# Kernel optimization log

Measured on AMD Instinct MI355X. Metric: run time of the kernel, lower is better.

Reference implementation:

```python
import jax
import jax.numpy as jnp
from jax import lax
import numpy as np

D_MODEL = 1024
BATCH = 8
SEQ = 8192
DEPTH = 2

GLA_HEADS = 4
GLA_DK = 64
GLA_DV = 128
GLA_GATE_RANK = 16
GLA_GATE_TEMP = 16.0
GLA_CHUNK = 64
NSA_HEADS = 8
NSA_KV_GROUPS = 2
NSA_HPG = NSA_HEADS // NSA_KV_GROUPS
NSA_DH = 64
NSA_CMP_BLOCK = 32
NSA_CMP_STRIDE = 16
NSA_CMP_HIDDEN = 128
NSA_SEL_BLOCK = 64
NSA_TOPN = 16
NSA_WINDOW = 512
NSA_QBLOCK = 128
NSA_BRANCHES = 3
SGU_WIDTH = 2 * D_MODEL
SGU_GROUPS = 8
SGU_CHUNK = 128
FFN_HIDDEN = 4 * D_MODEL
NORM_EPS = 1e-6
NEG_BIG = -1e30
POS_BIG = 1e30

EVEN_PROJ_SIZES = (GLA_HEADS * GLA_DK, GLA_HEADS * GLA_DK, GLA_HEADS * GLA_DV, GLA_GATE_RANK, GLA_HEADS * GLA_DV, NSA_HEADS * NSA_DH, NSA_KV_GROUPS * NSA_DH, NSA_KV_GROUPS * NSA_DH, NSA_KV_GROUPS * NSA_DH, NSA_KV_GROUPS * NSA_DH, NSA_KV_GROUPS * NSA_DH, NSA_KV_GROUPS * NSA_DH, NSA_HEADS * NSA_BRANCHES)
EVEN_PROJ_WIDTH = sum(EVEN_PROJ_SIZES)
EVEN_MIX_WIDTH = GLA_HEADS * GLA_DV + NSA_HEADS * NSA_DH


def _rms_norm(x, g):
    xf = x.astype(jnp.float32)
    y = xf * lax.rsqrt(jnp.mean(xf * xf, axis=-1, keepdims=True) + NORM_EPS)
    return (y * g).astype(x.dtype)


def _masked_softmax(s, mask):
    m = mask.astype(jnp.float32)
    s = jnp.where(mask, s, NEG_BIG)
    p = jnp.exp(s - jnp.max(s, axis=-1, keepdims=True)) * m
    return p / jnp.maximum(jnp.sum(p, axis=-1, keepdims=True), 1e-30)


def _squared_relu_mlp(x, w1, w2):
    h = jax.nn.relu(x @ w1)
    return (h * h) @ w2


def _gla(q, k, v, g_lr, r, w_gate, b_gate, norm_g):
    f32 = jnp.float32
    bsz, seq, _ = q.shape
    c = GLA_CHUNK
    nc = seq // c
    glog = jax.nn.log_sigmoid((g_lr @ w_gate + b_gate).astype(f32)) / GLA_GATE_TEMP

    def chunks(t, d):
        return t.astype(f32).reshape(bsz, nc, c, GLA_HEADS, d).transpose(0, 3, 1, 2, 4)

    qc = chunks(q, GLA_DK) * (GLA_DK ** -0.5)
    kc = chunks(k, GLA_DK)
    vc = chunks(v, GLA_DV)
    b = jnp.cumsum(chunks(glog, GLA_DK), axis=3)
    b_last = b[:, :, :, -1:, :]
    q_t = qc * jnp.exp(b)
    k_t = kc * jnp.exp(-b)
    k_end = kc * jnp.exp(b_last - b)
    causal = jnp.tril(jnp.ones((c, c), dtype=bool))
    a = jnp.where(causal, jnp.einsum('bhnid,bhnjd->bhnij', q_t, k_t), 0.0)
    o_intra = jnp.einsum('bhnij,bhnjv->bhniv', a, vc)
    ds = jnp.einsum('bhnjd,bhnjv->bhndv', k_end, vc)
    decay = jnp.exp(b_last[:, :, :, 0, :])

    def step(state, inp):
        dec, d = inp
        return dec[..., None] * state + d, state

    s0 = jnp.zeros((bsz, GLA_HEADS, GLA_DK, GLA_DV), f32)
    _, s_prev = lax.scan(step, s0, (jnp.moveaxis(decay, 2, 0), jnp.moveaxis(ds, 2, 0)))
    s_prev = jnp.moveaxis(s_prev, 0, 2)
    o = o_intra + jnp.einsum('bhnid,bhndv->bhniv', q_t, s_prev)
    o = o.transpose(0, 2, 3, 1, 4).reshape(bsz, seq, GLA_HEADS, GLA_DV)
    o = o * lax.rsqrt(jnp.mean(o * o, axis=-1, keepdims=True) + NORM_EPS) * norm_g
    o = o.reshape(bsz, seq, GLA_HEADS * GLA_DV) * jax.nn.silu(r.astype(f32))
    return o.astype(q.dtype)


def _nsa(q, kc, vc, ks, vs, kw, vw, gate_logits, cmp_pos, cmp_w1, cmp_w2):
    f32 = jnp.float32
    bsz, seq, _ = q.shape
    g_n, hpg, dh, qb_len, w = NSA_KV_GROUPS, NSA_HPG, NSA_DH, NSA_QBLOCK, NSA_WINDOW
    n_qb = seq // qb_len
    n_cmp = (seq - NSA_CMP_BLOCK) // NSA_CMP_STRIDE + 1
    n_sel = seq // NSA_SEL_BLOCK
    topn = min(NSA_TOPN, n_sel)
    scale = dh ** -0.5

    def kv_heads(t):
        return t.reshape(bsz, seq, g_n, dh)

    cmp_idx = jnp.arange(n_cmp)[:, None] * NSA_CMP_STRIDE + jnp.arange(NSA_CMP_BLOCK)[None, :]

    def compress(t, i):
        blocks = kv_heads(t)[:, cmp_idx] + cmp_pos[i][None, None, :, None, :]
        blocks = blocks.transpose(0, 3, 1, 2, 4).reshape(bsz, g_n, n_cmp, NSA_CMP_BLOCK * dh)
        return jax.nn.gelu(blocks @ cmp_w1[i]) @ cmp_w2[i]

    k_cmp = compress(kc, 0)
    v_cmp = compress(vc, 1)
    cmp_start = jnp.arange(n_cmp) * NSA_CMP_STRIDE
    cmp_end = cmp_start + NSA_CMP_BLOCK - 1
    sel_start = jnp.arange(n_sel) * NSA_SEL_BLOCK
    overlap = ((cmp_start[:, None] < sel_start[None, :] + NSA_SEL_BLOCK)
               & (cmp_start[:, None] + NSA_CMP_BLOCK > sel_start[None, :])).astype(f32)

    k_sel = kv_heads(ks).reshape(bsz, n_sel, NSA_SEL_BLOCK, g_n, dh).transpose(0, 3, 1, 2, 4)
    v_sel = kv_heads(vs).reshape(bsz, n_sel, NSA_SEL_BLOCK, g_n, dh).transpose(0, 3, 1, 2, 4)
    pad = ((0, 0), (0, 0), (w, 0), (0, 0))
    k_win = jnp.pad(kv_heads(kw).transpose(0, 2, 1, 3), pad)
    v_win = jnp.pad(kv_heads(vw).transpose(0, 2, 1, 3), pad)

    qb = (q * scale).reshape(bsz, n_qb, qb_len, g_n, hpg, dh).transpose(1, 0, 3, 4, 2, 5)
    gb = jax.nn.sigmoid(gate_logits.astype(f32)).reshape(bsz, n_qb, qb_len, g_n, hpg, NSA_BRANCHES)
    gb = gb.transpose(1, 0, 3, 4, 2, 5)
    b_ix = jnp.arange(bsz)[:, None, None, None]
    g_ix = jnp.arange(g_n)[None, :, None, None]
    within = jnp.arange(NSA_SEL_BLOCK)
    win_off = jnp.arange(qb_len + w)
    sel_j = jnp.arange(n_sel)

    def block(args):
        n, qn, gn = args
        t = n * qb_len + jnp.arange(qb_len)
        s_c = jnp.einsum('bghqd,bgcd->bghqc', qn, k_cmp).astype(f32)
        p_c = _masked_softmax(s_c, cmp_end[None, :] <= t[:, None])
        o_c = jnp.einsum('bghqc,bgcd->bghqd', p_c.astype(v_cmp.dtype), v_cmp)
        imp = jnp.einsum('bgqc,cj->bgqj', jnp.sum(p_c, axis=2), overlap)
        cur = t // NSA_SEL_BLOCK
        forced = (sel_j[None, :] == 0) | (sel_j[None, :] == cur[:, None]) | (sel_j[None, :] == cur[:, None] - 1)
        allowed = sel_start[None, :] <= t[:, None]
        score = jnp.where(forced, POS_BIG, jnp.where(allowed, imp, NEG_BIG))
        top_val, top_idx = lax.top_k(score, topn)
        blk_ok = top_val > 0.5 * NEG_BIG
        k_g = k_sel[b_ix, g_ix, top_idx]
        v_g = v_sel[b_ix, g_ix, top_idx]
        kpos = top_idx[..., None] * NSA_SEL_BLOCK + within
        ok = blk_ok[..., None] & (kpos <= t[None, None, :, None, None])
        s_s = jnp.einsum('bghqd,bgqnkd->bghqnk', qn, k_g).astype(f32)
        s_s = s_s.reshape(bsz, g_n, hpg, qb_len, topn * NSA_SEL_BLOCK)
        p_s = _masked_softmax(s_s, ok.reshape(bsz, g_n, 1, qb_len, topn * NSA_SEL_BLOCK))
        p_s = p_s.reshape(bsz, g_n, hpg, qb_len, topn, NSA_SEL_BLOCK).astype(v_g.dtype)
        o_s = jnp.einsum('bghqnk,bgqnkd->bghqd', p_s, v_g)
        k_w = lax.dynamic_slice_in_dim(k_win, n * qb_len, qb_len + w, axis=2)
        v_w = lax.dynamic_slice_in_dim(v_win, n * qb_len, qb_len + w, axis=2)
        kpos_w = n * qb_len - w + win_off
        ok_w = (kpos_w[None, :] >= 0) & (kpos_w[None, :] <= t[:, None]) & (kpos_w[None, :] > t[:, None] - w)
        s_w = jnp.einsum('bghqd,bgkd->bghqk', qn, k_w).astype(f32)
        p_w = _masked_softmax(s_w, ok_w)
        o_w = jnp.einsum('bghqk,bgkd->bghqd', p_w.astype(v_w.dtype), v_w)
        out = gn[..., 0:1] * o_c + gn[..., 1:2] * o_s + gn[..., 2:3] * o_w
        return out.astype(q.dtype)

    o = lax.map(block, (jnp.arange(n_qb), qb, gb))
    return o.transpose(1, 0, 4, 2, 3, 5).reshape(bsz, seq, NSA_HEADS * dh)


def _even_mixer(x, w_in, w_out, gla_w_gate, gla_b_gate, gla_norm, nsa_gate_b, nsa_cmp_pos, nsa_cmp_w1, nsa_cmp_w2):
    offsets = [int(o) for o in np.cumsum(EVEN_PROJ_SIZES)[:-1]]
    gq, gk, gv, glr, gr, nq, kc, vc, ks, vs, kw, vw, ng = jnp.split(x @ w_in, offsets, axis=-1)
    o_a = _gla(gq, gk, gv, glr, gr, gla_w_gate, gla_b_gate, gla_norm)
    o_b = _nsa(nq, kc, vc, ks, vs, kw, vw, ng + nsa_gate_b, nsa_cmp_pos, nsa_cmp_w1, nsa_cmp_w2)
    return jnp.concatenate([o_a, o_b], axis=-1) @ w_out


def _sgu_mixer(x, w_in, ln_g, ln_b, w_s, b_s, w_out):
    bsz, seq, _ = x.shape
    h = jax.nn.gelu(x @ w_in)
    u, v = jnp.split(h, 2, axis=-1)
    vf = v.astype(jnp.float32)
    mu = jnp.mean(vf, axis=-1, keepdims=True)
    var = jnp.mean((vf - mu) ** 2, axis=-1, keepdims=True)
    v = ((vf - mu) * lax.rsqrt(var + NORM_EPS) * ln_g + ln_b).astype(x.dtype)
    n_ch = seq // SGU_CHUNK
    v = v.reshape(bsz, n_ch, SGU_CHUNK, SGU_GROUPS, SGU_WIDTH // SGU_GROUPS)
    w_causal = jnp.where(jnp.tril(jnp.ones((SGU_CHUNK, SGU_CHUNK), dtype=bool)), w_s, 0.0)
    mixed = jnp.einsum('gts,bnsgc->bntgc', w_causal, v) + b_s.T[:, :, None]
    y = u * mixed.reshape(bsz, seq, SGU_WIDTH)
    return y @ w_out


def setup_inputs(seed: int = 0) -> dict:
    key = jax.random.key(seed)
    k = jax.random.split(key, 20)
    ne = (DEPTH + 1) // 2
    no = DEPTH // 2
    f32 = jnp.float32

    def normal(kk, shape):
        return jax.random.normal(kk, shape, f32)

    def dense(kk, shape, fan_in):
        return normal(kk, shape) * (fan_in ** -0.5)

    return {
        'x': normal(k[0], (BATCH, SEQ, D_MODEL)),
        'norm_g': 1.0 + 0.05 * normal(k[1], (DEPTH, 4, D_MODEL)),
        'ffn_w1': dense(k[2], (DEPTH, D_MODEL, FFN_HIDDEN), D_MODEL),
        'ffn_w2': dense(k[3], (DEPTH, FFN_HIDDEN, D_MODEL), FFN_HIDDEN),
        'e_w_in': dense(k[4], (ne, D_MODEL, EVEN_PROJ_WIDTH), D_MODEL),
        'e_w_out': dense(k[5], (ne, EVEN_MIX_WIDTH, D_MODEL), EVEN_MIX_WIDTH),
        'gla_w_gate': dense(k[6], (ne, GLA_GATE_RANK, GLA_HEADS * GLA_DK), GLA_GATE_RANK),
        'gla_b_gate': 0.1 * normal(k[7], (ne, GLA_HEADS * GLA_DK)),
        'gla_norm': 1.0 + 0.05 * normal(k[8], (ne, GLA_HEADS, GLA_DV)),
        'nsa_gate_b': 0.1 * normal(k[9], (ne, NSA_HEADS * NSA_BRANCHES)),
        'nsa_cmp_pos': 0.1 * normal(k[10], (ne, 2, NSA_CMP_BLOCK, NSA_DH)),
        'nsa_cmp_w1': dense(k[11], (ne, 2, NSA_CMP_BLOCK * NSA_DH, NSA_CMP_HIDDEN), NSA_CMP_BLOCK * NSA_DH),
        'nsa_cmp_w2': dense(k[12], (ne, 2, NSA_CMP_HIDDEN, NSA_DH), NSA_CMP_HIDDEN),
        'o_w_in': dense(k[13], (no, D_MODEL, 2 * SGU_WIDTH), D_MODEL),
        'o_ln_g': 1.0 + 0.05 * normal(k[14], (no, SGU_WIDTH)),
        'o_ln_b': 0.02 * normal(k[15], (no, SGU_WIDTH)),
        'o_w_s': dense(k[16], (no, SGU_GROUPS, SGU_CHUNK, SGU_CHUNK), SGU_CHUNK),
# ... rest of the reference not shown
```

## Files before the change

### kernel.hip

```cpp
#include <hip/hip_runtime.h>
#include <hip/hip_cooperative_groups.h>
#include <cstdio>
namespace cg = cooperative_groups;

#ifndef MEGA
#define MEGA 1
#endif

typedef unsigned short bf16_t;
typedef short bf16x8 __attribute__((ext_vector_type(8)));
typedef short s16x4 __attribute__((ext_vector_type(4)));
typedef float f32x16 __attribute__((ext_vector_type(16)));
typedef float f32v2 __attribute__((ext_vector_type(2)));
typedef __bf16 bf16v2 __attribute__((ext_vector_type(2)));
typedef unsigned u32x4 __attribute__((ext_vector_type(4)));
typedef unsigned u32x2 __attribute__((ext_vector_type(2)));
#define DI __device__ __forceinline__
DI int tid_opaque() { int t = threadIdx.x; asm volatile("" : "+v"(t)); return t; }
#define TIDX tid_opaque()

constexpr int T_TOK = 65536, SEQ = 8192, DM = 1024;
constexpr int PW = 3072;
constexpr int C_GQ = 0, C_GK = 256, C_GV = 512, C_GLR = 1024, C_GR = 1040, C_NQ = 1552, C_KC = 2064, C_VC = 2192,
              C_KS = 2320, C_VS = 2448, C_KW = 2576, C_VW = 2704, C_NG = 2832;
constexpr float EPS = 1e-6f;
constexpr int NTHR = 512, WPB = 8, LDS_BYTES = 131072 + 64;
constexpr size_t MiB = 1024ull * 1024ull;
constexpr size_t W_FFN1_0 = 0, W_FFN1_1 = 8 * MiB, W_FFN2_0 = 16 * MiB, W_FFN2_1 = 24 * MiB, W_EIN = 32 * MiB, W_EOUT = 38 * MiB,
                 W_OIN = 40 * MiB, W_OOUT = 48 * MiB, W_CW1 = 52 * MiB, W_CW2 = 53 * MiB, W_BIAS1 = 53 * MiB + 65536,
                 W_CNT = 53 * MiB + 131072;
constexpr size_t R1 = 64 * MiB, R2 = 576 * MiB, R3 = 704 * MiB, R4 = 832 * MiB, R5 = 960 * MiB;
constexpr size_t R_KCMP = R5, R_VCMPT = R5 + 1 * MiB, R_VST = R5 + 2 * MiB, R_VWT = R5 + 18 * MiB, R_DECAY = R5 + 34 * MiB;

struct Params {
  const float* x; const float* norm_g; const float* ffn_w1; const float* ffn_w2; const float* e_w_in; const float* e_w_out;
  const float* gla_w_gate; const float* gla_b_gate; const float* gla_norm; const float* nsa_gate_b; const float* cmp_pos;
  const float* cmp_w1; const float* cmp_w2; const float* o_w_in; const float* o_ln_g; const float* o_ln_b; const float* o_w_s;
  const float* o_b_s; const float* o_w_out;
  float* out; char* ws;
};

DI int crow(int r, int kb) { return (r & 3) + 8 * (r >> 2) + 4 * kb; }
DI f32x16 mfma(bf16x8 a, bf16x8 b, f32x16 c) { return __builtin_amdgcn_mfma_f32_32x32x16_bf16(a, b, c, 0, 0, 0); }
DI unsigned pk2(float a, float b) { f32v2 v = {a, b}; bf16v2 r = __builtin_convertvector(v, bf16v2); return __builtin_bit_cast(unsigned, r); }
DI bf16_t f2bf(float a) { return (bf16_t)(pk2(a, 0.f) & 0xffffu); }
DI float bf2f(bf16_t u) { return __uint_as_float(((unsigned)u) << 16); }
DI float bflo(unsigned u) { return __uint_as_float(u << 16); }
DI float bfhi(unsigned u) { return __uint_as_float(u & 0xffff0000u); }
DI bf16x8 pack8(float a0, float a1, float a2, float a3, float a4, float a5, float a6, float a7) {
  u32x4 p; p[0] = pk2(a0, a1); p[1] = pk2(a2, a3); p[2] = pk2(a4, a5); p[3] = pk2(a6, a7);
  return __builtin_bit_cast(bf16x8, p);
}
DI bf16x8 ld2x4(const bf16_t* p) {
  s16x4 lo = *(const s16x4*)p; s16x4 hi = *(const s16x4*)(p + 8);
  return __builtin_shufflevector(lo, hi, 0, 1, 2, 3, 4, 5, 6, 7);
}
DI float wave_sum(float v) {
#pragma unroll
  for (int o = 32; o > 0; o >>= 1) v += __shfl_xor(v, o);
  return v;
}
DI f32x16 zero16() { f32x16 z;
#pragma unroll
  for (int i = 0; i < 16; ++i) z[i] = 0.f; return z; }
DI float gelu_tanh(float x) { float u = 1.5957691216f * (x + 0.044715f * x * x * x); return x / (1.f + __expf(-u)); }
DI float sigmoidf_(float x) { return 1.f / (1.f + __expf(-x)); }

DI void conv_weight(const float* __restrict__ src, bf16_t* __restrict__ dst, int K, int N, int Npad) {
  const long total = (long)Npad * (K >> 3);
  const long stride = (long)gridDim.x * blockDim.x;
  for (long i = (long)blockIdx.x * blockDim.x + TIDX; i < total; i += stride) {
    const int n = (int)(i % Npad); const int k8 = (int)(i / Npad);
    float v[8];
#pragma unroll
    for (int j = 0; j < 8; ++j) v[j] = (n < N) ? src[(size_t)(k8 * 8 + j) * N + n] : 0.f;
    u32x4 o; o[0] = pk2(v[0], v[1]); o[1] = pk2(v[2], v[3]); o[2] = pk2(v[4], v[5]); o[3] = pk2(v[6], v[7]);
    *(u32x4*)(dst + (size_t)n * K + k8 * 8) = o;
  }
}

DI void prenorm_rows(const float* __restrict__ x, const float* __restrict__ g, bf16_t* __restrict__ xn) {
  const int lane = TIDX & 63, wave = TIDX >> 6;
  const int nw = gridDim.x * WPB;
  for (int row = blockIdx.x * WPB + wave; row < T_TOK; row += nw) {
    const float4* xr = (const float4*)(x + (size_t)row * DM);
    float4 a[4]; float ss = 0.f;
#pragma unroll
    for (int k = 0; k < 4; ++k) { a[k] = xr[k * 64 + lane]; ss += a[k].x * a[k].x + a[k].y * a[k].y + a[k].z * a[k].z + a[k].w * a[k].w; }
    ss = wave_sum(ss);
    const float rs = rsqrtf(ss * (1.f / DM) + EPS);
#pragma unroll
    for (int k = 0; k < 4; ++k) {
      const float4 gg = ((const float4*)g)[k * 64 + lane];
      u32x2 o; o[0] = pk2(a[k].x * rs * gg.x, a[k].y * rs * gg.y); o[1] = pk2(a[k].z * rs * gg.z, a[k].w * rs * gg.w);
      *(u32x2*)(xn + (size_t)row * DM + k * 256 + lane * 4) = o;
    }
  }
}

DI void resnorm_rows(const bf16_t* __restrict__ m, const float* hin, float* hout, const float* __restrict__ gpost,
                             const float* __restrict__ gnext, bf16_t* __restrict__ xn) {
  const int lane = TIDX & 63, wave = TIDX >> 6;
  const int nw = gridDim.x * WPB;
  for (int row = blockIdx.x * WPB + wave; row < T_TOK; row += nw) {
    float mv[16]; float ss = 0.f;
#pragma unroll
    for (int k = 0; k < 4; ++k) {
      const u32x2 u = *(const u32x2*)(m + (size_t)row * DM + k * 256 + lane * 4);
      mv[k * 4 + 0] = bflo(u[0]); mv[k * 4 + 1] = bfhi(u[0]); mv[k * 4 + 2] = bflo(u[1]); mv[k * 4 + 3] = bfhi(u[1]);
    }
#pragma unroll
    for (int i = 0; i < 16; ++i) ss += mv[i] * mv[i];
    ss = wave_sum(ss);
    const float rs = rsqrtf(ss * (1.f / DM) + EPS);
    float hv[16]; float s2 = 0.f;
#pragma unroll
    for (int k = 0; k < 4; ++k) {
      const float4 h4 = ((const float4*)(hin + (size_t)row * DM))[k * 64 + lane];
      const float4 gg = ((const float4*)gpost)[k * 64 + lane];
      hv[k * 4 + 0] = h4.x + mv[k * 4 + 0] * rs * gg.x; hv[k * 4 + 1] = h4.y + mv[k * 4 + 1] * rs * gg.y;
      hv[k * 4 + 2] = h4.z + mv[k * 4 + 2] * rs * gg.z; hv[k * 4 + 3] = h4.w + mv[k * 4 + 3] * rs * gg.w;
      float4 o; o.x = hv[k * 4 + 0]; o.y = hv[k * 4 + 1]; o.z = hv[k * 4 + 2]; o.w = hv[k * 4 + 3];
      ((float4*)(hout + (size_t)row * DM))[k * 64 + lane] = o;
    }
    if (xn) {
#pragma unroll
      for (int i = 0; i < 16; ++i) s2 += hv[i] * hv[i];
      s2 = wave_sum(s2);
      const float r2 = rsqrtf(s2 * (1.f / DM) + EPS);
#pragma unroll
      for (int k = 0; k < 4; ++k) {
        const float4 gg = ((const float4*)gnext)[k * 64 + lane];
        u32x2 o; o[0] = pk2(hv[k * 4 + 0] * r2 * gg.x, hv[k * 4 + 1] * r2 * gg.y); o[1] = pk2(hv[k * 4 + 2] * r2 * gg.z, hv[k * 4 + 3] * r2 * gg.w);
        *(u32x2*)(xn + (size_t)row * DM + k * 256 + lane * 4) = o;
      }
    }
  }
}

DI void phase_prep(const Params& P) {
  char* ws = P.ws;
  conv_weight(P.ffn_w1, (bf16_t*)(ws + W_FFN1_0), 1024, 4096, 4096);
  conv_weight(P.ffn_w1 + (size_t)1024 * 4096, (bf16_t*)(ws + W_FFN1_1), 1024, 4096, 4096);
  conv_weight(P.ffn_w2, (bf16_t*)(ws + W_FFN2_0), 4096, 1024, 1024);
  conv_weight(P.ffn_w2 + (size_t)1024 * 4096, (bf16_t*)(ws + W_FFN2_1), 4096, 1024, 1024);
  conv_weight(P.e_w_in, (bf16_t*)(ws + W_EIN), 1024, 2856, PW);
  conv_weight(P.e_w_out, (bf16_t*)(ws + W_EOUT), 1024, 1024, 1024);
  conv_weight(P.o_w_in, (bf16_t*)(ws + W_OIN), 1024, 4096, 4096);
  conv_weight(P.o_w_out, (bf16_t*)(ws + W_OOUT), 2048, 1024, 1024);
  conv_weight(P.cmp_w1, (bf16_t*)(ws + W_CW1), 2048, 128, 128);
  conv_weight(P.cmp_w1 + 2048 * 128, (bf16_t*)(ws + W_CW1) + 128 * 2048, 2048, 128, 128);
  conv_weight(P.cmp_w2, (bf16_t*)(ws + W_CW2), 128, 64, 64);
  conv_weight(P.cmp_w2 + 128 * 64, (bf16_t*)(ws + W_CW2) + 64 * 128, 128, 64, 64);
  const int lane = TIDX & 63, wave = TIDX >> 6;
  const int gw = blockIdx.x * WPB + wave;
  if (gw < 256) {
    const int i = gw >> 7, hid = gw & 127;
    float s = 0.f;
    for (int kk = lane; kk < 2048; kk += 64) s += P.cmp_pos[i * 2048 + kk] * P.cmp_w1[((size_t)i * 2048 + kk) * 128 + hid];
    s = wave_sum(s);
    if (lane == 0) ((float*)(ws + W_BIAS1))[gw] = s;
  }
  const int gt = blockIdx.x * blockDim.x + TIDX;
  if (gt < 16) ((unsigned*)(ws + W_CNT))[gt] = 0u;
  if (gt < 16 * 64) {
    const int bg = gt >> 6, d = gt & 63;
    ((bf16_t*)(ws + R_KCMP))[((size_t)bg * 512 + 511) * 64 + d] = 0;
    ((bf16_t*)(ws + R_VCMPT))[((size_t)bg * 64 + d) * 512 + 511] = 0;
  }
  prenorm_rows(P.x, P.norm_g, (bf16_t*)(ws + R2));
}

namespace pg8 {
#define PG8_LAS __attribute__((address_space(3)))
typedef float f32x4 __attribute__((ext_vector_type(4)));
constexpr int BM = 256, BK = 64, HALF = 128, HTB = HALF * BK * 2, STAGE_BYTES = 8 * HTB, NXCD = 8, WGM = 8;
DI int lds_byte(int r, int c) { const int st = (r >> 4) * 2 + (c >> 5), rr = r & 15, cc = c & 31, ob = rr * 64 + cc * 2; return st * 1024 + (ob ^ (((ob >> 9) & 1) << 5)); }
DI void stage_rc(int b, int& R, int& C) { const int st = b / 1024, sb = b % 1024, swz = sb ^ (((sb >> 9) & 1) << 5); R = (st >> 1) * 16 + swz / 64; C = (st & 1) * 32 + (swz % 64) / 2; }
DI int perm32(int rho) { const int n = rho >> 4, i = rho & 15; return 8 * (i >> 2) + 4 * n + (i & 3); }
struct Unit { int pm, pn; };
struct Gemm { const bf16_t* A; const bf16_t* Bt; int M, N, K; };
struct StaticOrder {
  int nM, nN, nwg, G, c;
  DI void init(int M, int N, int G_, int c_) { nM = M / BM; nN = N / BM; nwg = nM * nN; G = G_; c = c_; }
  DI bool next(int i, Unit& u) const {
    const long L = (long)i * G + c; if (L >= nwg) return false;
    int wgid = (int)L; { const int q = nwg / NXCD, r = nwg % NXCD, xcd = wgid % NXCD, off = wgid / NXCD; wgid = (xcd < r ? xcd * (q + 1) : r * (q + 1) + (xcd - r) * q) + off; }
    const int nig = WGM * nN, gid = wgid / nig, fm = gid * WGM, gsz = (nM - fm) < WGM ? (nM - fm) : WGM;
    u.pm = fm + ((wgid % nig) % gsz); u.pn = (wgid % nig) / gsz; return true;
  }
};
template <int ACT> struct EpiB {
  static constexpr bool PERM = true;
  bf16_t* O; int ldc;
  DI void operator()(const f32x4 (&acc)[2][2][4][2], const Unit& u, int wr, int wc, int fr, int fq) const {
    const int row0 = u.pm * BM + wr * 64 + fr; const int col0 = u.pn * BM + wc * 32 + 8 * fq;
#pragma unroll
    for (int ai = 0; ai < 2; ++ai)
#pragma unroll
      for (int m = 0; m < 4; ++m) {
        bf16_t* rowp = O + (size_t)(row0 + ai * HALF + m * 16) * ldc + col0;
#pragma unroll
        for (int bj = 0; bj < 2; ++bj) {
          f32x4 v0 = acc[ai][bj][m][0], v1 = acc[ai][bj][m][1];
          if (ACT == 1) {
#pragma unroll
// ... 634 lines not shown
    const float g0 = sigmoidf_(bf2f(qrow[C_NG + head * 3 + 0]) + P.nsa_gate_b[head * 3 + 0]);
#pragma unroll
    for (int gq = 0; gq < 4; ++gq) {
      u32x2 u0, u1;
      u0[0] = pk2(g0 * o0[gq * 4], g0 * o0[gq * 4 + 1]); u0[1] = pk2(g0 * o0[gq * 4 + 2], g0 * o0[gq * 4 + 3]);
      u1[0] = pk2(g0 * o1[gq * 4], g0 * o1[gq * 4 + 1]); u1[1] = pk2(g0 * o1[gq * 4 + 2], g0 * o1[gq * 4 + 3]);
      *(u32x2*)(mix + tokq * DM + 512 + head * 64 + 8 * gq + 4 * kb) = u0;
      *(u32x2*)(mix + tokq * DM + 512 + head * 64 + 32 + 8 * gq + 4 * kb) = u1;
    }
  }
  asm volatile("s_waitcnt lgkmcnt(0)" ::: "memory");
  __builtin_amdgcn_wave_barrier();
  unsigned mk0 = 0, mk1 = 0, mk2 = 0, mk3 = 0;
  for (int q = 0; q < 32; ++q) {
    const int tqq = t0 + q, cur = tqq >> 6;
    const float v0 = imp[lane * 32 + q], v1 = imp[(lane + 64) * 32 + q];
    const int j0 = lane, j1 = lane + 64;
    const float s0 = (j0 == 0 || j0 == cur || j0 == cur - 1) ? 1e30f : (j0 <= cur ? v0 : -1e30f);
    const float s1 = (j1 == cur || j1 == cur - 1) ? 1e30f : (j1 <= cur ? v1 : -1e30f);
    int c0 = 0, c1 = 0;
#pragma unroll
    for (int k = 0; k < 64; ++k) {
      const float a0 = __int_as_float(__builtin_amdgcn_readlane(__float_as_int(s0), k));
      const float a1 = __int_as_float(__builtin_amdgcn_readlane(__float_as_int(s1), k));
      c0 += ((a0 > s0) || (a0 == s0 && k < lane)) ? 1 : 0;
      c0 += (a1 > s0) ? 1 : 0;
      c1 += (a0 >= s1) ? 1 : 0;
      c1 += ((a1 > s1) || (a1 == s1 && k < lane)) ? 1 : 0;
    }
    const bool sel0 = (s0 > -5e29f) && (c0 < 16);
    const bool sel1 = (s1 > -5e29f) && (c1 < 16);
    const unsigned long long blo = __ballot(sel0), bhi = __ballot(sel1);
    if (l32 == q) { mk0 = (unsigned)blo; mk1 = (unsigned)(blo >> 32); mk2 = (unsigned)bhi; mk3 = (unsigned)(bhi >> 32); }
  }
  asm volatile("" ::: "memory");
  __syncthreads();
  const bf16_t* ksel = proj + (size_t)b * SEQ * PW + C_KS + g * 64;
  const bf16_t* kwin = proj + (size_t)b * SEQ * PW + C_KW + g * 64;
  const bf16_t* vsT = (const bf16_t*)(P.ws + R_VST) + (size_t)(b * 2 + g) * 64 * SEQ;
  const bf16_t* vwT = (const bf16_t*)(P.ws + R_VWT) + (size_t)(b * 2 + g) * 64 * SEQ;
  const int st1 = 4 * qb + 3, wst0 = qb > 2 ? 4 * qb - 8 : 0;
  for (int hh = 0; hh < 4; ++hh) {
    const int head = g * 4 + hh;
    bf16x8 qf[4];
#pragma unroll
    for (int i = 0; i < 4; ++i) qf[i] = *(const bf16x8*)(qrow + C_NQ + head * 64 + i * 16 + kb * 8);
    f32x16 a0 = zero16(), a1 = zero16(); float m = -1e30f, l = 0.f;
    nsa_branch<false>(ksel, vsT, smem, 0, st1, qt, tq, qf, mk0, mk1, mk2, mk3, a0, a1, m, l);
    float lt = half_sum(l);
    const float g1 = sigmoidf_(bf2f(qrow[C_NG + head * 3 + 1]) + P.nsa_gate_b[head * 3 + 1]);
    const float f1 = g1 / fmaxf(lt, 1e-30f);
#pragma unroll
    for (int gq = 0; gq < 4; ++gq) {
      bf16_t* d0 = mix + tokq * DM + 512 + head * 64 + 8 * gq + 4 * kb;
      bf16_t* d1 = d0 + 32;
      const u32x2 p0 = *(const u32x2*)d0, p1 = *(const u32x2*)d1;
      u32x2 u0, u1;
      u0[0] = pk2(bflo(p0[0]) + f1 * a0[gq * 4], bfhi(p0[0]) + f1 * a0[gq * 4 + 1]);
      u0[1] = pk2(bflo(p0[1]) + f1 * a0[gq * 4 + 2], bfhi(p0[1]) + f1 * a0[gq * 4 + 3]);
      u1[0] = pk2(bflo(p1[0]) + f1 * a1[gq * 4], bfhi(p1[0]) + f1 * a1[gq * 4 + 1]);
      u1[1] = pk2(bflo(p1[1]) + f1 * a1[gq * 4 + 2], bfhi(p1[1]) + f1 * a1[gq * 4 + 3]);
      *(u32x2*)d0 = u0; *(u32x2*)d1 = u1;
    }
    a0 = zero16(); a1 = zero16(); m = -1e30f; l = 0.f;
    nsa_branch<true>(kwin, vwT, smem, wst0, st1, qt, tq, qf, 0u, 0u, 0u, 0u, a0, a1, m, l);
    lt = half_sum(l);
    const float g2 = sigmoidf_(bf2f(qrow[C_NG + head * 3 + 2]) + P.nsa_gate_b[head * 3 + 2]);
    const float f2 = g2 / fmaxf(lt, 1e-30f);
#pragma unroll
    for (int gq = 0; gq < 4; ++gq) {
      bf16_t* d0 = mix + tokq * DM + 512 + head * 64 + 8 * gq + 4 * kb;
      bf16_t* d1 = d0 + 32;
      const u32x2 p0 = *(const u32x2*)d0, p1 = *(const u32x2*)d1;
      u32x2 u0, u1;
      u0[0] = pk2(bflo(p0[0]) + f2 * a0[gq * 4], bfhi(p0[0]) + f2 * a0[gq * 4 + 1]);
      u0[1] = pk2(bflo(p0[1]) + f2 * a0[gq * 4 + 2], bfhi(p0[1]) + f2 * a0[gq * 4 + 3]);
      u1[0] = pk2(bflo(p1[0]) + f2 * a1[gq * 4], bfhi(p1[0]) + f2 * a1[gq * 4 + 1]);
      u1[1] = pk2(bflo(p1[1]) + f2 * a1[gq * 4 + 2], bfhi(p1[1]) + f2 * a1[gq * 4 + 3]);
      *(u32x2*)d0 = u0; *(u32x2*)d1 = u1;
    }
  }
}

DI void sgu_item(const Params& P, int item, char* smem) {
  const bf16_t* H = (const bf16_t*)(P.ws + R1);
  bf16_t* Y = (bf16_t*)(P.ws + R2);
  float* smu = (float*)smem; float* srs = smu + 128; float* sc1 = srs + 128; float* srw = sc1 + 128;
  bf16_t* sW = (bf16_t*)(srw + 128); bf16_t* sV = sW + 128 * 136;
  const int tid = TIDX & 255, lane = tid & 63, wave = tid >> 6, l32 = lane & 31, kb = lane >> 5;
  const size_t tok0 = (size_t)item * 128;
  for (int tt = 0; tt < 32; ++tt) {
    const int t = wave * 32 + tt;
    const bf16_t* vr = H + (tok0 + t) * 4096 + 2048;
    float s = 0.f, s2 = 0.f;
#pragma unroll
    for (int k = 0; k < 4; ++k) {
      const u32x4 u = *(const u32x4*)(vr + k * 512 + lane * 8);
#pragma unroll
      for (int e = 0; e < 4; ++e) { const float a = bflo(u[e]), c = bfhi(u[e]); s += a + c; s2 += a * a + c * c; }
    }
    s = wave_sum(s); s2 = wave_sum(s2);
    const float mu = s * (1.f / 2048.f);
    const float var = fmaxf(s2 * (1.f / 2048.f) - mu * mu, 0.f);
    if (lane == 0) { smu[t] = mu; srs[t] = rsqrtf(var + EPS); }
  }
  __syncthreads();
  for (int g = 0; g < 8; ++g) {
    {
      const int t = tid >> 1, half = tid & 1;
      const float* wrow = P.o_w_s + ((size_t)g * 128 + t) * 128 + half * 64;
      float c1 = 0.f, rw = 0.f;
#pragma unroll 1
      for (int c8 = 0; c8 < 8; ++c8) {
        const float4 f0 = *(const float4*)(wrow + c8 * 8), f1 = *(const float4*)(wrow + c8 * 8 + 4);
        float wv[8] = {f0.x, f0.y, f0.z, f0.w, f1.x, f1.y, f1.z, f1.w};
        float ov[8];
#pragma unroll
        for (int e = 0; e < 8; ++e) {
          const int s = half * 64 + c8 * 8 + e;
          const float w = (s <= t) ? wv[e] : 0.f;
          rw += w;
          const float wp = bf2f(f2bf(w * srs[s]));
          c1 += wp * smu[s];
          ov[e] = wp;
        }
        u32x4 o; o[0] = pk2(ov[0], ov[1]); o[1] = pk2(ov[2], ov[3]); o[2] = pk2(ov[4], ov[5]); o[3] = pk2(ov[6], ov[7]);
        *(u32x4*)(sW + t * 136 + half * 64 + c8 * 8) = o;
      }
      c1 += __shfl_xor(c1, 1); rw += __shfl_xor(rw, 1);
      if (half == 0) { sc1[t] = c1; srw[t] = rw; }
    }
    for (int sub = 0; sub < 4; ++sub) {
      const int ch0 = g * 256 + sub * 64;
      {
        const int s = tid >> 1, half = tid & 1;
        const bf16_t* src = H + (tok0 + s) * 4096 + 2048 + ch0 + half * 32;
#pragma unroll
        for (int c = 0; c < 4; ++c) {
          const u32x4 u = *(const u32x4*)(src + c * 8);
#pragma unroll
          for (int e = 0; e < 4; ++e) {
            sV[(half * 32 + c * 8 + 2 * e) * 136 + s] = (bf16_t)(u[e] & 0xffffu);
            sV[(half * 32 + c * 8 + 2 * e + 1) * 136 + s] = (bf16_t)(u[e] >> 16);
          }
        }
      }
      __syncthreads();
      f32x16 acc0 = zero16(), acc1 = zero16();
      const int nks = 2 * (wave + 1);
      for (int ks = 0; ks < nks; ++ks) {
        const bf16x8 a = *(const bf16x8*)(sW + (wave * 32 + l32) * 136 + ks * 16 + kb * 8);
        const bf16x8 b0 = *(const bf16x8*)(sV + (l32)*136 + ks * 16 + kb * 8);
        const bf16x8 b1 = *(const bf16x8*)(sV + (32 + l32) * 136 + ks * 16 + kb * 8);
        acc0 = mfma(a, b0, acc0); acc1 = mfma(a, b1, acc1);
      }
#pragma unroll
      for (int ct = 0; ct < 2; ++ct) {
        const int ch = ch0 + ct * 32 + l32;
        const float lg = P.o_ln_g[ch], lb = P.o_ln_b[ch];
#pragma unroll
        for (int r = 0; r < 16; ++r) {
          const int t = wave * 32 + crow(r, kb);
          const float a = ct ? acc1[r] : acc0[r];
          const float mixed = lg * (a - sc1[t]) + lb * srw[t] + P.o_b_s[g * 128 + t];
          const float u = bf2f(H[(tok0 + t) * 4096 + ch]);
          Y[(tok0 + t) * 2048 + ch] = f2bf(u * mixed);
          if ((r & 3) == 3) __builtin_amdgcn_sched_barrier(0);
        }
      }
      __syncthreads();
    }
  }
}

constexpr int NPHASE = 17;
DI void run_phase(const Params& P, int ph, char* smem) {
  char* ws = P.ws;
  bf16_t* r1 = (bf16_t*)(ws + R1); bf16_t* r2 = (bf16_t*)(ws + R2); bf16_t* r3 = (bf16_t*)(ws + R3); bf16_t* r4 = (bf16_t*)(ws + R4);
  unsigned* cnt = (unsigned*)(ws + W_CNT);
  const int lane = TIDX & 63, wave = TIDX >> 6, half = TIDX >> 8;
  char* hsmem = smem + half * 65536;
  switch (ph) {
    case 0: phase_prep(P); break;
    case 1: gemm_run<0>(r2, (const bf16_t*)(ws + W_EIN), PW, 1024, r1, PW, smem); break;
    case 2: {
      nsa_transpose_v(P);
      if (blockIdx.x < 64) nsa_compress_task(P, blockIdx.x * WPB + wave);
      volatile int* s_item = (volatile int*)(smem + LDS_BYTES - 16);
      for (;;) {
        __syncthreads();
        if (TIDX == 0) *s_item = (int)atomicAdd(cnt + 0, 1u);
        __syncthreads();
        const int pair = *s_item;
        if (pair >= 2048) break;
        gla_p1_item(P, pair * 2 + half, hsmem);
      }
    } break;
    case 3: gla_scan(P);
    case 30: {
      volatile int* s_item = (volatile int*)(smem + 131072);
      for (;;) {
        __syncthreads();
        if (TIDX == 0) *s_item = (int)atomicAdd(cnt + 1, 1u);
        __syncthreads();
        const int it = *s_item;
        if (it >= 512) break;
        nsa_block(P, (it & 15) >> 1, it & 1, 31 - (it >> 4), smem);
      }
    } break;
    case 4:
      for (int item = blockIdx.x * 2 + half; item < 4096; item += gridDim.x * 2) gla_p3_item(P, item, hsmem);
      break;
    case 5: gemm_run<0>(r3, (const bf16_t*)(ws + W_EOUT), 1024, 1024, r4, 1024, smem); break;
    case 6: resnorm_rows(r4, P.x, P.out, P.norm_g + 1 * 1024, P.norm_g + 2 * 1024, r2); break;
    case 7: gemm_run<1>(r2, (const bf16_t*)(ws + W_FFN1_0), 4096, 1024, r1, 4096, smem); break;
    case 8: gemm_run<0>(r1, (const bf16_t*)(ws + W_FFN2_0), 1024, 4096, r4, 1024, smem); break;
    case 9: resnorm_rows(r4, P.out, P.out, P.norm_g + 3 * 1024, P.norm_g + 4 * 1024, r2); break;
    case 10: gemm_run<2>(r2, (const bf16_t*)(ws + W_OIN), 4096, 1024, r1, 4096, smem); break;
    case 11:
      for (int item = blockIdx.x * 2 + half; item < 512; item += gridDim.x * 2) sgu_item(P, item, hsmem);
      break;
    case 12: gemm_run<0>(r2, (const bf16_t*)(ws + W_OOUT), 1024, 2048, r4, 1024, smem); break;
    case 13: resnorm_rows(r4, P.out, P.out, P.norm_g + 5 * 1024, P.norm_g + 6 * 1024, r2); break;
    case 14: gemm_run<1>(r2, (const bf16_t*)(ws + W_FFN1_1), 4096, 1024, r1, 4096, smem); break;
    case 15: gemm_run<0>(r1, (const bf16_t*)(ws + W_FFN2_1), 1024, 4096, r4, 1024, smem); break;
    case 16: resnorm_rows(r4, P.out, P.out, P.norm_g + 7 * 1024, nullptr, nullptr); break;
    default: break;
  }
}

#if !MEGA
extern __shared__ __attribute__((aligned(16))) unsigned char lds_dyn[];
__global__ void __launch_bounds__(NTHR, 2) k_phase(Params P, int ph) {
  char* smem = (char*)lds_dyn;
  run_phase(P, ph, smem);
}
#endif

#if MEGA
extern __shared__ __attribute__((aligned(16))) unsigned char lds_dyn[];
__global__ void __launch_bounds__(NTHR, 2) k_mega(Params P) {
  char* smem = (char*)lds_dyn;
  cg::grid_group grid = cg::this_grid();
#ifndef PROBE
#define PROBE 0
#endif
#define GEMM_PH(n) run_phase(P, n, smem); grid.sync(); if (PROBE == 1) { run_phase(P, n, smem); grid.sync(); }
  run_phase(P, 0, smem); grid.sync();
  GEMM_PH(1)
  run_phase(P, 2, smem); grid.sync();
  run_phase(P, 3, smem); grid.sync();
  if (PROBE == 2) {
    if (blockIdx.x == 0 && TIDX == 0) ((unsigned*)(P.ws + W_CNT))[1] = 0u;
    grid.sync();
    run_phase(P, 30, smem); grid.sync();
  }
  run_phase(P, 4, smem); grid.sync();
  GEMM_PH(5)
  run_phase(P, 6, smem); grid.sync();
  GEMM_PH(7)
  GEMM_PH(8)
  run_phase(P, 9, smem); grid.sync();
  GEMM_PH(10)
  run_phase(P, 11, smem); grid.sync();
  GEMM_PH(12)
  run_phase(P, 13, smem); grid.sync();
  GEMM_PH(14)
  GEMM_PH(15)
  run_phase(P, 16, smem);
}
#endif

extern "C" void kernel_launch(void* const* d_in, const int* in_sizes, int n_in, void* d_out, int out_size, void* d_ws, size_t ws_size,
                              hipStream_t stream) {
  Params p{};
  p.x = (const float*)d_in[0]; p.norm_g = (const float*)d_in[1]; p.ffn_w1 = (const float*)d_in[2]; p.ffn_w2 = (const float*)d_in[3];
  p.e_w_in = (const float*)d_in[4]; p.e_w_out = (const float*)d_in[5]; p.gla_w_gate = (const float*)d_in[6]; p.gla_b_gate = (const float*)d_in[7];
  p.gla_norm = (const float*)d_in[8]; p.nsa_gate_b = (const float*)d_in[9]; p.cmp_pos = (const float*)d_in[10]; p.cmp_w1 = (const float*)d_in[11];
  p.cmp_w2 = (const float*)d_in[12]; p.o_w_in = (const float*)d_in[13]; p.o_ln_g = (const float*)d_in[14]; p.o_ln_b = (const float*)d_in[15];
  p.o_w_s = (const float*)d_in[16]; p.o_b_s = (const float*)d_in[17]; p.o_w_out = (const float*)d_in[18];
  p.out = (float*)d_out; p.ws = (char*)d_ws;
  if (ws_size < 1024ull * MiB) { fprintf(stderr, "workspace too small: %zu\n", ws_size); return; }
  static int grid_blocks = 0;
  if (!grid_blocks) {
    int dev = 0, cus = 0, per_cu = 0;
    (void)hipGetDevice(&dev);
    (void)hipDeviceGetAttribute(&cus, hipDeviceAttributeMultiprocessorCount, dev);
#if MEGA
    if (hipFuncSetAttribute((const void*)k_mega, hipFuncAttributeMaxDynamicSharedMemorySize, LDS_BYTES) != hipSuccess) fprintf(stderr, "hipFuncSetAttribute failed\n");
    (void)hipOccupancyMaxActiveBlocksPerMultiprocessor(&per_cu, (const void*)k_mega, NTHR, LDS_BYTES);
#else
    if (hipFuncSetAttribute((const void*)k_phase, hipFuncAttributeMaxDynamicSharedMemorySize, LDS_BYTES) != hipSuccess) fprintf(stderr, "hipFuncSetAttribute failed\n");
    (void)hipOccupancyMaxActiveBlocksPerMultiprocessor(&per_cu, (const void*)k_phase, NTHR, LDS_BYTES);
#endif
    if (per_cu < 1) fprintf(stderr, "occupancy query returned %d\n", per_cu);
    grid_blocks = cus;
  }
#if MEGA
  void* args[] = {&p};
  hipError_t e = hipLaunchCooperativeKernel((void*)k_mega, dim3(grid_blocks), dim3(NTHR), args, LDS_BYTES, stream);
  if (e != hipSuccess) fprintf(stderr, "cooperative launch failed: %s (grid %d)\n", hipGetErrorString(e), grid_blocks);
#else
  for (int ph = 0; ph < NPHASE; ++ph) k_phase<<<grid_blocks, NTHR, LDS_BYTES, stream>>>(p, ph);
#endif
}
```

Baseline: 6.913 ms.

## Store residual stream in bf16 and restructure SGU with whole-block MFMA tiling

After: 6.524 ms. 1.06x faster.

```diff
diff --git a/kernel.hip b/kernel.hip
--- a/kernel.hip
+++ b/kernel.hip
@@ -98,8 +98,9 @@
   }
 }
 
-DI void resnorm_rows(const bf16_t* __restrict__ m, const float* hin, float* hout, const float* __restrict__ gpost,
-                             const float* __restrict__ gnext, bf16_t* __restrict__ xn) {
+template <bool HIN_F32, bool HOUT_F32>
+DI void resnorm_rows(const bf16_t* __restrict__ m, const float* __restrict__ hin_f, const bf16_t* hin_b, float* __restrict__ hout_f,
+                     bf16_t* hout_b, const float* __restrict__ gpost, const float* __restrict__ gnext, bf16_t* __restrict__ xn) {
   const int lane = TIDX & 63, wave = TIDX >> 6;
   const int nw = gridDim.x * WPB;
   for (int row = blockIdx.x * WPB + wave; row < T_TOK; row += nw) {
@@ -109,19 +110,34 @@
       const u32x2 u = *(const u32x2*)(m + (size_t)row * DM + k * 256 + lane * 4);
       mv[k * 4 + 0] = bflo(u[0]); mv[k * 4 + 1] = bfhi(u[0]); mv[k * 4 + 2] = bflo(u[1]); mv[k * 4 + 3] = bfhi(u[1]);
     }
+    float hv[16];
+#pragma unroll
+    for (int k = 0; k < 4; ++k) {
+      if (HIN_F32) {
+        const float4 h4 = ((const float4*)(hin_f + (size_t)row * DM))[k * 64 + lane];
+        hv[k * 4 + 0] = h4.x; hv[k * 4 + 1] = h4.y; hv[k * 4 + 2] = h4.z; hv[k * 4 + 3] = h4.w;
+      } else {
+        const u32x2 u = *(const u32x2*)(hin_b + (size_t)row * DM + k * 256 + lane * 4);
+        hv[k * 4 + 0] = bflo(u[0]); hv[k * 4 + 1] = bfhi(u[0]); hv[k * 4 + 2] = bflo(u[1]); hv[k * 4 + 3] = bfhi(u[1]);
+      }
+    }
 #pragma unroll
     for (int i = 0; i < 16; ++i) ss += mv[i] * mv[i];
     ss = wave_sum(ss);
     const float rs = rsqrtf(ss * (1.f / DM) + EPS);
-    float hv[16]; float s2 = 0.f;
+    float s2 = 0.f;
 #pragma unroll
     for (int k = 0; k < 4; ++k) {
-      const float4 h4 = ((const float4*)(hin + (size_t)row * DM))[k * 64 + lane];
       const float4 gg = ((const float4*)gpost)[k * 64 + lane];
-      hv[k * 4 + 0] = h4.x + mv[k * 4 + 0] * rs * gg.x; hv[k * 4 + 1] = h4.y + mv[k * 4 + 1] * rs * gg.y;
-      hv[k * 4 + 2] = h4.z + mv[k * 4 + 2] * rs * gg.z; hv[k * 4 + 3] = h4.w + mv[k * 4 + 3] * rs * gg.w;
-      float4 o; o.x = hv[k * 4 + 0]; o.y = hv[k * 4 + 1]; o.z = hv[k * 4 + 2]; o.w = hv[k * 4 + 3];
-      ((float4*)(hout + (size_t)row * DM))[k * 64 + lane] = o;
+      hv[k * 4 + 0] += mv[k * 4 + 0] * rs * gg.x; hv[k * 4 + 1] += mv[k * 4 + 1] * rs * gg.y;
+      hv[k * 4 + 2] += mv[k * 4 + 2] * rs * gg.z; hv[k * 4 + 3] += mv[k * 4 + 3] * rs * gg.w;
+      if (HOUT_F32) {
+        float4 o; o.x = hv[k * 4 + 0]; o.y = hv[k * 4 + 1]; o.z = hv[k * 4 + 2]; o.w = hv[k * 4 + 3];
+        ((float4*)(hout_f + (size_t)row * DM))[k * 64 + lane] = o;
+      } else {
+        u32x2 o; o[0] = pk2(hv[k * 4 + 0], hv[k * 4 + 1]); o[1] = pk2(hv[k * 4 + 2], hv[k * 4 + 3]);
+        *(u32x2*)(hout_b + (size_t)row * DM + k * 256 + lane * 4) = o;
+      }
     }
     if (xn) {
 #pragma unroll
@@ -922,94 +938,126 @@
   }
 }
 
+DI s16x4 lds_tr(const char* p) { return __builtin_amdgcn_ds_read_tr16_b64_v4i16((__attribute__((address_space(3))) s16x4*)p); }
 DI void sgu_item(const Params& P, int item, char* smem) {
   const bf16_t* H = (const bf16_t*)(P.ws + R1);
-  bf16_t* Y = (bf16_t*)(P.ws + R2);
+  bf16_t* Y = (bf16_t*)P.out;
   float* smu = (float*)smem; float* srs = smu + 128; float* sc1 = srs + 128; float* srw = sc1 + 128;
-  bf16_t* sW = (bf16_t*)(srw + 128); bf16_t* sV = sW + 128 * 136;
-  const int tid = TIDX & 255, lane = tid & 63, wave = tid >> 6, l32 = lane & 31, kb = lane >> 5;
+  bf16_t* sW = (bf16_t*)(smem + 2048);
+  char* sV = smem + 2048 + 34816;
+  const int tid = TIDX, lane = tid & 63, wave = __builtin_amdgcn_readfirstlane(tid >> 6), l32 = lane & 31, kb = lane >> 5;
   const size_t tok0 = (size_t)item * 128;
-  for (int tt = 0; tt < 32; ++tt) {
-    const int t = wave * 32 + tt;
-    const bf16_t* vr = H + (tok0 + t) * 4096 + 2048;
-    float s = 0.f, s2 = 0.f;
-#pragma unroll
-    for (int k = 0; k < 4; ++k) {
-      const u32x4 u = *(const u32x4*)(vr + k * 512 + lane * 8);
-#pragma unroll
-      for (int e = 0; e < 4; ++e) { const float a = bflo(u[e]), c = bfhi(u[e]); s += a + c; s2 += a * a + c * c; }
-    }
-    s = wave_sum(s); s2 = wave_sum(s2);
-    const float mu = s * (1.f / 2048.f);
-    const float var = fmaxf(s2 * (1.f / 2048.f) - mu * mu, 0.f);
-    if (lane == 0) { smu[t] = mu; srs[t] = rsqrtf(var + EPS); }
-  }
-  __syncthreads();
+#pragma unroll 1
+  for (int tb = 0; tb < 16; tb += 4) {
+    u32x4 uu[4][4];
+#pragma unroll
+    for (int a = 0; a < 4; ++a)
+#pragma unroll
+      for (int k = 0; k < 4; ++k) uu[a][k] = *(const u32x4*)(H + (tok0 + wave * 16 + tb + a) * 4096 + 2048 + k * 512 + lane * 8);
+#pragma unroll
+    for (int a = 0; a < 4; ++a) {
+      float sm = 0.f, s2 = 0.f;
+#pragma unroll
+      for (int k = 0; k < 4; ++k)
+#pragma unroll
+        for (int e = 0; e < 4; ++e) { const float x0 = bflo(uu[a][k][e]), x1 = bfhi(uu[a][k][e]); sm += x0 + x1; s2 += x0 * x0 + x1 * x1; }
+      sm = wave_sum(sm); s2 = wave_sum(s2);
+      const float mu = sm * (1.f / 2048.f);
+      const float var = fmaxf(s2 * (1.f / 2048.f) - mu * mu, 0.f);
+      if (lane == 0) { smu[wave * 16 + tb + a] = mu; srs[wave * 16 + tb + a] = rsqrtf(var + EPS); }
+    }
+  }
+  __syncthreads();
+  const int srow = tid >> 5, schunk = tid & 31;
+#pragma unroll 1
   for (int g = 0; g < 8; ++g) {
+    u32x4 vreg[8], ureg[8];
+#pragma unroll
+    for (int i = 0; i < 8; ++i) {
+      const bf16_t* hp = H + (tok0 + srow + 16 * i) * 4096 + g * 256 + schunk * 8;
+      vreg[i] = *(const u32x4*)(hp + 2048);
+      ureg[i] = *(const u32x4*)hp;
+    }
     {
-      const int t = tid >> 1, half = tid & 1;
-      const float* wrow = P.o_w_s + ((size_t)g * 128 + t) * 128 + half * 64;
+      const int t = tid >> 2, qr = tid & 3;
+      const float* wrow = P.o_w_s + ((size_t)g * 128 + t) * 128 + qr * 32;
       float c1 = 0.f, rw = 0.f;
 #pragma unroll 1
-      for (int c8 = 0; c8 < 8; ++c8) {
+      for (int c8 = 0; c8 < 4; ++c8) {
         const float4 f0 = *(const float4*)(wrow + c8 * 8), f1 = *(const float4*)(wrow + c8 * 8 + 4);
         float wv[8] = {f0.x, f0.y, f0.z, f0.w, f1.x, f1.y, f1.z, f1.w};
         float ov[8];
 #pragma unroll
         for (int e = 0; e < 8; ++e) {
-          const int s = half * 64 + c8 * 8 + e;
-          const float w = (s <= t) ? wv[e] : 0.f;
+          const int sx = qr * 32 + c8 * 8 + e;
+          const float w = (sx <= t) ? wv[e] : 0.f;
           rw += w;
-          const float wp = bf2f(f2bf(w * srs[s]));
-          c1 += wp * smu[s];
+          const float wp = bf2f(f2bf(w * srs[sx]));
+          c1 += wp * smu[sx];
           ov[e] = wp;
         }
         u32x4 o; o[0] = pk2(ov[0], ov[1]); o[1] = pk2(ov[2], ov[3]); o[2] = pk2(ov[4], ov[5]); o[3] = pk2(ov[6], ov[7]);
-        *(u32x4*)(sW + t * 136 + half * 64 + c8 * 8) = o;
+        *(u32x4*)(sW + t * 136 + qr * 32 + c8 * 8) = o;
       }
       c1 += __shfl_xor(c1, 1); rw += __shfl_xor(rw, 1);
-      if (half == 0) { sc1[t] = c1; srw[t] = rw; }
-    }
-    for (int sub = 0; sub < 4; ++sub) {
-      const int ch0 = g * 256 + sub * 64;
-      {
-        const int s = tid >> 1, half = tid & 1;
-        const bf16_t* src = H + (tok0 + s) * 4096 + 2048 + ch0 + half * 32;
+      c1 += __shfl_xor(c1, 2); rw += __shfl_xor(rw, 2);
+      if (qr == 0) { sc1[t] = c1; srw[t] = rw; }
+    }
+#pragma unroll
+    for (int i = 0; i < 8; ++i) *(u32x4*)(sV + (srow + 16 * i) * 544 + schunk * 16) = vreg[i];
+    __syncthreads();
+    const int tt = wave & 3, chh = wave >> 2;
+    f32x16 acc[4];
+#pragma unroll
+    for (int c = 0; c < 4; ++c) acc[c] = zero16();
+    {
+      const int i16 = lane & 15, q = i16 >> 2, p = i16 & 3, gc = (lane >> 4) & 1;
+      const char* vb = sV + (8 * kb + q) * 544 + (chh * 128 + gc * 16 + 4 * p) * 2;
+      const bf16_t* wb = sW + (tt * 32 + l32) * 136 + kb * 8;
+      const int nks = 2 * (tt + 1);
+      for (int ks = 0; ks < nks; ++ks) {
+        const bf16x8 wf = *(const bf16x8*)(wb + ks * 16);
 #pragma unroll
         for (int c = 0; c < 4; ++c) {
-          const u32x4 u = *(const u32x4*)(src + c * 8);
-#pragma unroll
-          for (int e = 0; e < 4; ++e) {
-            sV[(half * 32 + c * 8 + 2 * e) * 136 + s] = (bf16_t)(u[e] & 0xffffu);
-            sV[(half * 32 + c * 8 + 2 * e + 1) * 136 + s] = (bf16_t)(u[e] >> 16);
-          }
+          const s16x4 lo = lds_tr(vb + ks * 16 * 544 + c * 64);
+          const s16x4 hi = lds_tr(vb + (ks * 16 + 4) * 544 + c * 64);
+          const bf16x8 vf = __builtin_shufflevector(lo, hi, 0, 1, 2, 3, 4, 5, 6, 7);
+          acc[c] = mfma(vf, wf, acc[c]);
         }
       }
-      __syncthreads();
-      f32x16 acc0 = zero16(), acc1 = zero16();
-      const int nks = 2 * (wave + 1);
-      for (int ks = 0; ks < nks; ++ks) {
-        const bf16x8 a = *(const bf16x8*)(sW + (wave * 32 + l32) * 136 + ks * 16 + kb * 8);
-        const bf16x8 b0 = *(const bf16x8*)(sV + (l32)*136 + ks * 16 + kb * 8);
-        const bf16x8 b1 = *(const bf16x8*)(sV + (32 + l32) * 136 + ks * 16 + kb * 8);
-        acc0 = mfma(a, b0, acc0); acc1 = mfma(a, b1, acc1);
-      }
-#pragma unroll
-      for (int ct = 0; ct < 2; ++ct) {
-        const int ch = ch0 + ct * 32 + l32;
-        const float lg = P.o_ln_g[ch], lb = P.o_ln_b[ch];
-#pragma unroll
-        for (int r = 0; r < 16; ++r) {
-          const int t = wave * 32 + crow(r, kb);
-          const float a = ct ? acc1[r] : acc0[r];
-          const float mixed = lg * (a - sc1[t]) + lb * srw[t] + P.o_b_s[g * 128 + t];
-          const float u = bf2f(H[(tok0 + t) * 4096 + ch]);
-          Y[(tok0 + t) * 2048 + ch] = f2bf(u * mixed);
-          if ((r & 3) == 3) __builtin_amdgcn_sched_barrier(0);
+    }
+    __syncthreads();
+    {
+      const int t = tt * 32 + l32;
+      const float c1 = sc1[t], rw = srw[t], bs = P.o_b_s[g * 128 + t];
+#pragma unroll
+      for (int c = 0; c < 4; ++c)
+#pragma unroll
+        for (int gq = 0; gq < 4; ++gq) {
+          const int chl = (chh * 4 + c) * 32 + 8 * gq + 4 * kb;
+          const float4 lg = *(const float4*)(P.o_ln_g + g * 256 + chl), lb = *(const float4*)(P.o_ln_b + g * 256 + chl);
+          const float m0 = lg.x * (acc[c][gq * 4 + 0] - c1) + lb.x * rw + bs;
+          const float m1 = lg.y * (acc[c][gq * 4 + 1] - c1) + lb.y * rw + bs;
+          const float m2 = lg.z * (acc[c][gq * 4 + 2] - c1) + lb.z * rw + bs;
+          const float m3 = lg.w * (acc[c][gq * 4 + 3] - c1) + lb.w * rw + bs;
+          u32x2 o; o[0] = pk2(m0, m1); o[1] = pk2(m2, m3);
+          *(u32x2*)(sV + t * 520 + chl * 2) = o;
         }
-      }
-      __syncthreads();
-    }
+    }
+    __syncthreads();
+#pragma unroll
+    for (int i = 0; i < 8; ++i) {
+      const char* mp = sV + (srow + 16 * i) * 520 + schunk * 16;
+      const u32x2 ma = *(const u32x2*)mp, mb = *(const u32x2*)(mp + 8);
+      const u32x4 uu = ureg[i];
+      u32x4 o;
+      o[0] = pk2(bflo(uu[0]) * bflo(ma[0]), bfhi(uu[0]) * bfhi(ma[0]));
+      o[1] = pk2(bflo(uu[1]) * bflo(ma[1]), bfhi(uu[1]) * bfhi(ma[1]));
+      o[2] = pk2(bflo(uu[2]) * bflo(mb[0]), bfhi(uu[2]) * bfhi(mb[0]));
+      o[3] = pk2(bflo(uu[3]) * bflo(mb[1]), bfhi(uu[3]) * bfhi(mb[1]));
+      *(u32x4*)(Y + (tok0 + srow + 16 * i) * 2048 + g * 256 + schunk * 8) = o;
+    }
+    __syncthreads();
   }
 }
 
@@ -1052,19 +1100,19 @@
       for (int item = blockIdx.x * 2 + half; item < 4096; item += gridDim.x * 2) gla_p3_item(P, item, hsmem);
       break;
     case 5: gemm_run<0>(r3, (const bf16_t*)(ws + W_EOUT), 1024, 1024, r4, 1024, smem); break;
-    case 6: resnorm_rows(r4, P.x, P.out, P.norm_g + 1 * 1024, P.norm_g + 2 * 1024, r2); break;
+    case 6: resnorm_rows<true, false>(r4, P.x, nullptr, nullptr, r3, P.norm_g + 1 * 1024, P.norm_g + 2 * 1024, r2); break;
     case 7: gemm_run<1>(r2, (const bf16_t*)(ws + W_FFN1_0), 4096, 1024, r1, 4096, smem); break;
     case 8: gemm_run<0>(r1, (const bf16_t*)(ws + W_FFN2_0), 1024, 4096, r4, 1024, smem); break;
-    case 9: resnorm_rows(r4, P.out, P.out, P.norm_g + 3 * 1024, P.norm_g + 4 * 1024, r2); break;
+    case 9: resnorm_rows<false, false>(r4, nullptr, r3, nullptr, r3, P.norm_g + 3 * 1024, P.norm_g + 4 * 1024, r2); break;
     case 10: gemm_run<2>(r2, (const bf16_t*)(ws + W_OIN), 4096, 1024, r1, 4096, smem); break;
     case 11:
-      for (int item = blockIdx.x * 2 + half; item < 512; item += gridDim.x * 2) sgu_item(P, item, hsmem);
+      for (int item = blockIdx.x; item < 512; item += gridDim.x) sgu_item(P, item, smem);
       break;
-    case 12: gemm_run<0>(r2, (const bf16_t*)(ws + W_OOUT), 1024, 2048, r4, 1024, smem); break;
-    case 13: resnorm_rows(r4, P.out, P.out, P.norm_g + 5 * 1024, P.norm_g + 6 * 1024, r2); break;
+    case 12: gemm_run<0>((const bf16_t*)P.out, (const bf16_t*)(ws + W_OOUT), 1024, 2048, r4, 1024, smem); break;
+    case 13: resnorm_rows<false, false>(r4, nullptr, r3, nullptr, r3, P.norm_g + 5 * 1024, P.norm_g + 6 * 1024, r2); break;
     case 14: gemm_run<1>(r2, (const bf16_t*)(ws + W_FFN1_1), 4096, 1024, r1, 4096, smem); break;
     case 15: gemm_run<0>(r1, (const bf16_t*)(ws + W_FFN2_1), 1024, 4096, r4, 1024, smem); break;
-    case 16: resnorm_rows(r4, P.out, P.out, P.norm_g + 7 * 1024, nullptr, nullptr); break;
+    case 16: resnorm_rows<false, true>(r4, nullptr, r3, P.out, nullptr, P.norm_g + 7 * 1024, nullptr, nullptr); break;
     default: break;
   }
 }
@@ -1087,8 +1135,10 @@
 #endif
 #define GEMM_PH(n) run_phase(P, n, smem); grid.sync(); if (PROBE == 1) { run_phase(P, n, smem); grid.sync(); }
   run_phase(P, 0, smem); grid.sync();
+  if (PROBE == 3) { run_phase(P, 0, smem); grid.sync(); }
   GEMM_PH(1)
   run_phase(P, 2, smem); grid.sync();
+  if (PROBE == 4) { if (blockIdx.x == 0 && TIDX == 0) ((unsigned*)(P.ws + W_CNT))[0] = 0u; grid.sync(); run_phase(P, 2, smem); grid.sync(); }
   run_phase(P, 3, smem); grid.sync();
   if (PROBE == 2) {
     if (blockIdx.x == 0 && TIDX == 0) ((unsigned*)(P.ws + W_CNT))[1] = 0u;
@@ -1096,13 +1146,16 @@
     run_phase(P, 30, smem); grid.sync();
   }
   run_phase(P, 4, smem); grid.sync();
+  if (PROBE == 5) { run_phase(P, 4, smem); grid.sync(); }
   GEMM_PH(5)
   run_phase(P, 6, smem); grid.sync();
+  if (PROBE == 6) { run_phase(P, 6, smem); grid.sync(); run_phase(P, 6, smem); grid.sync(); run_phase(P, 6, smem); grid.sync(); }
   GEMM_PH(7)
   GEMM_PH(8)
   run_phase(P, 9, smem); grid.sync();
   GEMM_PH(10)
   run_phase(P, 11, smem); grid.sync();
+  if (PROBE == 7) { run_phase(P, 11, smem); grid.sync(); }
   GEMM_PH(12)
   run_phase(P, 13, smem); grid.sync();
   GEMM_PH(14)
```
